# Kernel optimization log

Measured on AMD Instinct MI355X. Metric: run time of the kernel, lower is better.

The kernel has to match this reference:

```python
"""Hybrid streaming-encoder trunk: DEPTH layers, each
  x += 1/2 * postnorm(SwiGLU(prenorm(x)))                       (macaron FFN #1)
  x += postnorm(W_o( sig(g_A)*P_A(GLU(S5(u))) + sig(g_B)*P_B(ChunkAttn(q,k,v)) ))
  x += 1/2 * postnorm(SwiGLU(prenorm(x)))                       (macaron FFN #2)
where u, q, k, v, g_A, g_B all come from ONE combined input projection of the
prenormed residual stream. All mixing is chunk-causal with CHUNK=64.
Input x: (BATCH, SEQ, D_MODEL) float32. Output: (BATCH, SEQ, D_MODEL).
"""
import math
import jax, jax.numpy as jnp
from jax import lax

D_MODEL = 1024
BATCH = 16
SEQ = 4096
DEPTH = 4

CHUNK = 64
SSM_WIDTH = D_MODEL // 2
SSM_GROUP = 16
SSM_GROUPS = SSM_WIDTH // SSM_GROUP
SSM_STATE = 64
DT_MIN = 1e-3
DT_MAX = 1e-1
ATT_WIDTH = D_MODEL // 2
ATT_HEAD_DIM = 64
ATT_HEADS = ATT_WIDTH // ATT_HEAD_DIM
LEFT_CHUNKS = 8
BAND = (LEFT_CHUNKS + 1) * CHUNK
MAX_REL = 128
N_REL = 2 * MAX_REL + 1
D_FF = ((8 * D_MODEL // 3 + 127) // 128) * 128
IN_WIDTH = SSM_WIDTH + 3 * ATT_WIDTH + 2 * D_MODEL
RMS_EPS = 1e-6
MASK_VALUE = -1e30


def rmsnorm(x, g):
    xf = x.astype(jnp.float32)
    y = xf * lax.rsqrt(jnp.mean(xf * xf, axis=-1, keepdims=True) + RMS_EPS)
    return (y * g.astype(jnp.float32)).astype(x.dtype)


def swiglu(h, w_gate, w_up, w_down):
    return (jax.nn.silu(h @ w_gate) * (h @ w_up)) @ w_down


def s5_scan(u, lam_re, lam_im, log_dt, b_re, b_im, c_re, c_im, d_skip):
    """u: (B,S,SSM_WIDTH). Complex diagonal SSM per group, ZOH discretised.
    lam_*: (G,P); log_dt: (G,); b_*: (G,P,H); c_*: (G,H,P); d_skip: (G,H)."""
    dtype = u.dtype
    bsz, seq, _ = u.shape
    f32 = jnp.float32
    uf = u.astype(f32).reshape(bsz, seq, SSM_GROUPS, SSM_GROUP)
    lr, li = lam_re.astype(f32), lam_im.astype(f32)
    dt = jnp.exp(log_dt.astype(f32))[:, None]
    mag = jnp.exp(lr * dt)
    ang = li * dt
    ab_re, ab_im = mag * jnp.cos(ang), mag * jnp.sin(ang)
    nr, ni = ab_re - 1.0, ab_im
    den = lr * lr + li * li
    f_re = (nr * lr + ni * li) / den
    f_im = (ni * lr - nr * li) / den
    br, bi = b_re.astype(f32), b_im.astype(f32)
    bb_re = f_re[..., None] * br - f_im[..., None] * bi
    bb_im = f_re[..., None] * bi + f_im[..., None] * br
    bu_re = jnp.einsum('bsgh,gph->bsgp', uf, bb_re)
    bu_im = jnp.einsum('bsgh,gph->bsgp', uf, bb_im)
    a_re = jnp.broadcast_to(ab_re, (1, seq, SSM_GROUPS, SSM_STATE))
    a_im = jnp.broadcast_to(ab_im, (1, seq, SSM_GROUPS, SSM_STATE))

    def combine(left, right):
        la_re, la_im, lb_re, lb_im = left
        ra_re, ra_im, rb_re, rb_im = right
        return (ra_re * la_re - ra_im * la_im,
                ra_re * la_im + ra_im * la_re,
                ra_re * lb_re - ra_im * lb_im + rb_re,
                ra_re * lb_im + ra_im * lb_re + rb_im)

    _, _, s_re, s_im = lax.associative_scan(combine, (a_re, a_im, bu_re, bu_im), axis=1)
    y = (jnp.einsum('bsgp,ghp->bsgh', s_re, c_re.astype(f32))
         - jnp.einsum('bsgp,ghp->bsgh', s_im, c_im.astype(f32))
         + d_skip.astype(f32) * uf)
    return y.reshape(bsz, seq, SSM_WIDTH).astype(dtype)


def chunk_attention(q, k, v, rel_bias):
    """q,k,v: (B,S,H,Dh); rel_bias: (H,N_REL). Each chunk attends to itself
    and the previous LEFT_CHUNKS chunks. Returns (B,S,H*Dh)."""
    bsz, seq = q.shape[0], q.shape[1]
    n_chunks = seq // CHUNK
    pad = LEFT_CHUNKS * CHUNK
    kp = jnp.pad(k, ((0, 0), (pad, 0), (0, 0), (0, 0)))
    vp = jnp.pad(v, ((0, 0), (pad, 0), (0, 0), (0, 0)))
    qc = q.reshape(bsz, n_chunks, CHUNK, ATT_HEADS, ATT_HEAD_DIM).transpose(1, 0, 2, 3, 4)
    rel = (jnp.arange(CHUNK)[:, None] + pad) - jnp.arange(BAND)[None, :]
    rel_idx = jnp.clip(rel, -MAX_REL, MAX_REL) + MAX_REL
    bias = rel_bias.astype(jnp.float32)[:, rel_idx]
    scale = ATT_HEAD_DIM ** -0.5

    def one_chunk(args):
        c, q_blk = args
        start = c * CHUNK
        k_band = lax.dynamic_slice_in_dim(kp, start, BAND, axis=1)
        v_band = lax.dynamic_slice_in_dim(vp, start, BAND, axis=1)
        s = jnp.einsum('bqhd,bkhd->bhqk', q_blk, k_band).astype(jnp.float32) * scale + bias
        valid = (start - pad + jnp.arange(BAND)) >= 0
        s = jnp.where(valid, s, MASK_VALUE)
        p = jax.nn.softmax(s, axis=-1).astype(v.dtype)
        return jnp.einsum('bhqk,bkhd->bqhd', p, v_band)

    out = lax.map(one_chunk, (jnp.arange(n_chunks), qc))
    return out.transpose(1, 0, 2, 3, 4).reshape(bsz, seq, ATT_WIDTH)


def hybrid_mixer(h, w_in, lam_re, lam_im, log_dt, b_re, b_im, c_re, c_im, d_skip,
                 w_glu_val, w_glu_gate, w_out_ssm, rel_bias, w_out_att, w_o):
    bsz, seq, _ = h.shape
    proj = h @ w_in
    o1 = SSM_WIDTH
    o2 = o1 + ATT_WIDTH
    o3 = o2 + ATT_WIDTH
    o4 = o3 + ATT_WIDTH
    o5 = o4 + D_MODEL
    u, q, k, v, g_a, g_b = jnp.split(proj, [o1, o2, o3, o4, o5], axis=-1)
    y_a = jax.nn.gelu(s5_scan(u, lam_re, lam_im, log_dt, b_re, b_im, c_re, c_im, d_skip))
    y_a = ((y_a @ w_glu_val) * jax.nn.sigmoid(y_a @ w_glu_gate)) @ w_out_ssm
    hs = (bsz, seq, ATT_HEADS, ATT_HEAD_DIM)
    y_b = chunk_attention(q.reshape(hs), k.reshape(hs), v.reshape(hs), rel_bias) @ w_out_att
    merged = jax.nn.sigmoid(g_a) * y_a + jax.nn.sigmoid(g_b) * y_b
    return merged @ w_o


def setup_inputs(seed: int = 0) -> dict:
    key = jax.random.key(seed)
    ks = jax.random.split(key, 20)
    f32 = jnp.float32
    L, G, P, H = DEPTH, SSM_GROUPS, SSM_STATE, SSM_GROUP

    def nrm(k, shape, scale):
        return jax.random.normal(k, shape, f32) * scale

    x = jax.random.normal(ks[0], (BATCH, SEQ, D_MODEL), f32)
    norm_gains = 1.0 + nrm(ks[1], (L, 6, D_MODEL), 0.05)
    ffn_w_gate = nrm(ks[2], (L, 2, D_MODEL, D_FF), D_MODEL ** -0.5)
    ffn_w_up = nrm(ks[3], (L, 2, D_MODEL, D_FF), D_MODEL ** -0.5)
    ffn_w_down = nrm(ks[4], (L, 2, D_FF, D_MODEL), D_FF ** -0.5)
    w_in = nrm(ks[5], (L, D_MODEL, IN_WIDTH), D_MODEL ** -0.5)
    lam_re = -0.5 + nrm(ks[6], (L, G, P), 0.01)
    lam_im = jnp.pi * jnp.arange(P, dtype=f32) + nrm(ks[7], (L, G, P), 0.01)
    log_dt = math.log(DT_MIN) + jax.random.uniform(ks[8], (L, G), f32) * (math.log(DT_MAX) - math.log(DT_MIN))
    b_re = nrm(ks[9], (L, G, P, H), (2 * H) ** -0.5)
    b_im = nrm(ks[10], (L, G, P, H), (2 * H) ** -0.5)
    c_re = nrm(ks[11], (L, G, H, P), P ** -0.5)
    c_im = nrm(ks[12], (L, G, H, P), P ** -0.5)
    d_skip = nrm(ks[13], (L, G, H), 1.0)
    w_glu_val = nrm(ks[14], (L, SSM_WIDTH, SSM_WIDTH), SSM_WIDTH ** -0.5)
    w_glu_gate = nrm(ks[15], (L, SSM_WIDTH, SSM_WIDTH), SSM_WIDTH ** -0.5)
    w_out_ssm = nrm(ks[16], (L, SSM_WIDTH, D_MODEL), SSM_WIDTH ** -0.5)
    rel_bias = nrm(ks[17], (L, ATT_HEADS, N_REL), 0.1)
    w_out_att = nrm(ks[18], (L, ATT_WIDTH, D_MODEL), ATT_WIDTH ** -0.5)
    w_o = nrm(ks[19], (L, D_MODEL, D_MODEL), D_MODEL ** -0.5)
    return {"x": x, "norm_gains": norm_gains, "ffn_w_gate": ffn_w_gate,
            "ffn_w_up": ffn_w_up, "ffn_w_down": ffn_w_down, "w_in": w_in,
            "lam_re": lam_re, "lam_im": lam_im, "log_dt": log_dt,
            "b_re": b_re, "b_im": b_im, "c_re": c_re, "c_im": c_im,
            "d_skip": d_skip, "w_glu_val": w_glu_val, "w_glu_gate": w_glu_gate,
            "w_out_ssm": w_out_ssm, "rel_bias": rel_bias, "w_out_att": w_out_att,
            "w_o": w_o}


def reference(x, norm_gains, ffn_w_gate, ffn_w_up, ffn_w_down, w_in,
              lam_re, lam_im, log_dt, b_re, b_im, c_re, c_im, d_skip,
              w_glu_val, w_glu_gate, w_out_ssm, rel_bias, w_out_att, w_o):
    for l in range(DEPTH):
        g = norm_gains[l]
        f1 = swiglu(rmsnorm(x, g[0]), ffn_w_gate[l, 0], ffn_w_up[l, 0], ffn_w_down[l, 0])
        x = x + 0.5 * rmsnorm(f1, g[1])
        m = hybrid_mixer(rmsnorm(x, g[2]), w_in[l], lam_re[l], lam_im[l], log_dt[l],
                         b_re[l], b_im[l], c_re[l], c_im[l], d_skip[l],
                         w_glu_val[l], w_glu_gate[l], w_out_ssm[l],
                         rel_bias[l], w_out_att[l], w_o[l])
        x = x + rmsnorm(m, g[3])
        f2 = swiglu(rmsnorm(x, g[4]), ffn_w_gate[l, 1], ffn_w_up[l, 1], ffn_w_down[l, 1])
        x = x + 0.5 * rmsnorm(f2, g[5])
    return x
```

## Files before the change

kernel.hip:

```cpp
#include <hip/hip_runtime.h>
#include <hip/hip_cooperative_groups.h>
#include <cstdio>
#include <cstdint>
namespace cg = cooperative_groups;

#define LAS __attribute__((address_space(3)))
#define GAS __attribute__((address_space(1)))
typedef unsigned short bf16_t;
typedef short bf16x8 __attribute__((ext_vector_type(8)));
typedef short s16x4 __attribute__((ext_vector_type(4)));
typedef float f32x4 __attribute__((ext_vector_type(4)));
typedef float f32x2 __attribute__((ext_vector_type(2)));
typedef float f32x16 __attribute__((ext_vector_type(16)));
typedef unsigned u32x4 __attribute__((ext_vector_type(4)));
typedef unsigned u32x2 __attribute__((ext_vector_type(2)));
typedef __bf16 bf2_t __attribute__((ext_vector_type(2)));
#define DI __device__ __forceinline__

constexpr int NTOK = 65536, DM = 1024, FF = 2816, NL = 4, NGRP = 32, SEQ = 4096;
constexpr float RMS_EPS = 1e-6f;
constexpr int NTHREADS = 512, NWAVES = 8;
constexpr int LDS_MAIN = 131072, LDS_BYTES = LDS_MAIN + 16;
#ifndef REP_GEMM
#define REP_GEMM 1
#endif
#ifndef REP_SYNC
#define REP_SYNC 1
#endif
#ifndef REP_EW
#define REP_EW 0
#endif
#ifndef REP_PRO
#define REP_PRO 1
#endif
#ifndef REP_CARRY
#define REP_CARRY 1
#endif
#ifndef REP_BUILD
#define REP_BUILD 1
#endif
#define GSYNC() do { _Pragma("unroll 1") for (int rs_ = 0; rs_ < REP_SYNC; ++rs_) xcd_barrier(xbar, wave); } while (0)
#ifndef REP_ATTN
#define REP_ATTN 1
#endif

constexpr size_t SZ_WGU = (size_t)5632 * 1024 * 2, SZ_WD = (size_t)1024 * 2816 * 2, SZ_WIN = (size_t)4096 * 1024 * 2;
constexpr size_t SZ_WGL = (size_t)1024 * 512 * 2, SZ_WOUT = (size_t)1024 * 1024 * 2, SZ_WO = (size_t)1024 * 1024 * 2;
constexpr size_t OFF_WGU = 0;
constexpr size_t OFF_WD = OFF_WGU + 8 * SZ_WGU;
constexpr size_t OFF_WIN = OFF_WD + 8 * SZ_WD;
constexpr size_t OFF_WGL = OFF_WIN + 4 * SZ_WIN;
constexpr size_t OFF_WOUT = OFF_WGL + 4 * SZ_WGL;
constexpr size_t OFF_WO = OFF_WOUT + 4 * SZ_WOUT;
constexpr size_t SZ_PW1 = (size_t)65 * 64 * 2 * 4;
constexpr size_t SZ_BB1 = (size_t)64 * 16 * 2 * 4;
constexpr size_t SZ_KE1 = (size_t)64 * 256 * 4;
constexpr size_t OFF_PW = OFF_WO + 4 * SZ_WO;
constexpr size_t OFF_BB = OFF_PW + 128 * SZ_PW1;
constexpr size_t OFF_KERN = OFF_BB + 128 * SZ_BB1;
constexpr size_t OFF_W1 = OFF_KERN + 128 * SZ_KE1;
constexpr size_t OFF_W2 = OFF_W1 + (size_t)32 * 256 * 1024 * 2;
constexpr size_t OFF_XN = OFF_W2 + (size_t)32 * 1024 * 1152 * 2;
constexpr size_t OFF_M1 = OFF_XN + (size_t)NTOK * 1024 * 2;
constexpr size_t OFF_SSP = OFF_M1 + (size_t)NTOK * 1024 * 2;
constexpr size_t OFF_RS = OFF_SSP + (size_t)64 * NTOK * 4;
constexpr size_t OFF_OV = OFF_RS + (size_t)NTOK * 4;
constexpr size_t OFF_H = OFF_OV;
constexpr size_t OFF_U = OFF_OV;
constexpr size_t OFF_Q = OFF_U + (size_t)32 * 1024 * 1152 * 2;
constexpr size_t OFF_K = OFF_Q + (size_t)NTOK * 512 * 2;
constexpr size_t OFF_VT = OFF_K + (size_t)NTOK * 512 * 2;
constexpr size_t OFF_SB = OFF_VT + (size_t)NTOK * 512 * 2;
constexpr size_t OFF_S = OFF_SB + (size_t)NTOK * 1024 * 2;
constexpr size_t OV_MIX = OFF_S + (size_t)32 * 1024 * 128 * 4 - OFF_OV;
constexpr size_t OV_FFN = (size_t)NTOK * 2816 * 2;
constexpr size_t OFF_BAR = OFF_OV + (OV_MIX > OV_FFN ? OV_MIX : OV_FFN);
constexpr size_t BAR_BYTES = 16384;
constexpr size_t WS_END = OFF_BAR + BAR_BYTES;

DI const char* uni_ptr(const char* p) { const unsigned long long v = (unsigned long long)p; const unsigned lo = __builtin_amdgcn_readfirstlane((unsigned)v), hi = __builtin_amdgcn_readfirstlane((unsigned)(v >> 32)); return (const char*)(((unsigned long long)hi << 32) | lo); }
DI int opaque_tid(int wave_s) { int t = wave_s * 64 + (int)__builtin_amdgcn_mbcnt_hi(~0u, __builtin_amdgcn_mbcnt_lo(~0u, 0u)); asm volatile("" : "+v"(t)); return t; }
DI unsigned pk2(float a, float b) { f32x2 v = {a, b}; bf2_t r = __builtin_convertvector(v, bf2_t); return __builtin_bit_cast(unsigned, r); }
DI float bflo(unsigned u) { return __uint_as_float(u << 16); }
DI float bfhi(unsigned u) { return __uint_as_float(u & 0xffff0000u); }
DI float shx(float v, int lane, int o) { return __int_as_float(__builtin_amdgcn_ds_bpermute((lane ^ o) << 2, __float_as_int(v))); }
DI float wave_sum(float v, int lane) {
#pragma unroll
    for (int o = 1; o < 64; o <<= 1) v += shx(v, lane, o);
    return v;
}
DI float fsigmoid(float x) { return __builtin_amdgcn_rcpf(1.f + __expf(-x)); }
DI float fsilu(float x) { return x * fsigmoid(x); }
DI float fgelu_tanh(float x) { return x * fsigmoid(1.5957691216f * (x + 0.044715f * x * x * x)); }
DI u32x4 pack8(const f32x4 a, const f32x4 b) { u32x4 w; w.x = pk2(a[0], a[1]); w.y = pk2(a[2], a[3]); w.z = pk2(b[0], b[1]); w.w = pk2(b[2], b[3]); return w; }
DI void unpack8(const u32x4 w, f32x4& a, f32x4& b) { a = (f32x4){bflo(w.x), bfhi(w.x), bflo(w.y), bfhi(w.y)}; b = (f32x4){bflo(w.z), bfhi(w.z), bflo(w.w), bfhi(w.w)}; }


#define XB_TMO      128
#define XB_XCNT(j)  (256  + 64 * (j))
#define XB_XSUB(j)  (1280 + 64 * (j))
#define XB_XGEN(j)  (2304 + 64 * (j))
#define XB_TOP      3328
#define XB_TOPGEN   3392
#define XCD_BAR_WORDS 3456
#define XB_SPIN_CAP (1u << 20)
DI unsigned xb_ld(unsigned* p)              { return __hip_atomic_load(p, __ATOMIC_RELAXED, __HIP_MEMORY_SCOPE_AGENT); }
DI unsigned xb_add(unsigned* p, unsigned v) { return __hip_atomic_fetch_add(p, v, __ATOMIC_RELAXED, __HIP_MEMORY_SCOPE_AGENT); }
DI unsigned xb_xcc_id() { return (unsigned)__builtin_amdgcn_s_getreg((3 << 11) | 20) & 0xFu; }
#define XB_SPIN(cond, bar) do { unsigned _sp = 0; while (cond) { __builtin_amdgcn_s_sleep(1); \
    if ((++_sp & 255u) == 0u) { if (xb_ld(&(bar)[XB_TMO])) break; if (_sp > XB_SPIN_CAP) { atomicAdd(&(bar)[XB_TMO], 1u); break; } } } } while (0)
struct XcdBarrier { unsigned* bar; unsigned x; volatile LAS unsigned* st; };
DI void xcd_barrier_complete(unsigned* bar, unsigned x, unsigned& nloc, unsigned& nx) {
    const unsigned G = gridDim.x;
    unsigned sum, cnt, mine, sp = 0u;
    for (;;) {
        sum = 0u; cnt = 0u; mine = 0u;
#pragma unroll
        for (unsigned j = 0; j < 16; ++j) { const unsigned c = xb_ld(&bar[XB_XCNT(j)]); sum += c; cnt += (c > 0u) ? 1u : 0u; mine = (j == x) ? c : mine; }
        if (sum == G) break;
        __builtin_amdgcn_s_sleep(1);
        if ((++sp & 255u) == 0u) { if (xb_ld(&bar[XB_TMO])) break; if (sp > XB_SPIN_CAP) { atomicAdd(&bar[XB_TMO], 1u); break; } }
    }
    nloc = mine > 0u ? mine : 1u; nx = cnt > 0u ? cnt : 1u;
}
DI void xcd_barrier(const XcdBarrier& b, int wave_s) {
    asm volatile("s_waitcnt vmcnt(0)" ::: "memory");
    __syncthreads();
    if (opaque_tid(wave_s) == 0) {
        unsigned* bar = b.bar;
        __builtin_amdgcn_s_waitcnt(0);
        unsigned nloc = b.st[0], nx = b.st[1];
        if (nloc == 0u) { xcd_barrier_complete(bar, b.x, nloc, nx); b.st[0] = nloc; b.st[1] = nx; }
        const unsigned old = xb_add(&bar[XB_XSUB(b.x)], 1u);
        const unsigned gen = old / nloc;
        if (old + 1u == (gen + 1u) * nloc) {
            __builtin_amdgcn_fence(__ATOMIC_RELEASE, "agent");
            asm volatile("s_waitcnt vmcnt(0)" ::: "memory");
            const unsigned og = xb_add(&bar[XB_TOP], 1u);
            const unsigned tg = og / nx;
            if (og + 1u == (tg + 1u) * nx) xb_add(&bar[XB_TOPGEN], 1u);
            else XB_SPIN(xb_ld(&bar[XB_TOPGEN]) == tg, bar);
            __builtin_amdgcn_fence(__ATOMIC_ACQUIRE, "agent");
            xb_add(&bar[XB_XGEN(b.x)], 1u);
            asm volatile("s_waitcnt vmcnt(0)" ::: "memory");
        } else {
            XB_SPIN(xb_ld(&bar[XB_XGEN(b.x)]) == gen, bar);
            __builtin_amdgcn_fence(__ATOMIC_ACQUIRE, "agent");
            asm volatile("s_waitcnt vmcnt(0)" ::: "memory");
        }
    }
    __syncthreads();
}

namespace pg8 {
constexpr int BM = 256, BK = 64, HALF = 128, HTB = HALF * BK * 2, STAGE_BYTES = 8 * HTB, NXCD = 8, WGM = 8;
DI int lds_byte(int r, int c) { const int st = (r >> 4) * 2 + (c >> 5), rr = r & 15, cc = c & 31, ob = rr * 64 + cc * 2; return st * 1024 + (ob ^ (((ob >> 9) & 1) << 5)); }
DI void stage_rc(int b, int& R, int& C) { const int st = b / 1024, sb = b % 1024, swz = sb ^ (((sb >> 9) & 1) << 5); R = (st >> 1) * 16 + swz / 64; C = (st & 1) * 32 + (swz % 64) / 2; }
DI int perm32(int rho) { const int n = rho >> 4, i = rho & 15; return 8 * (i >> 2) + 4 * n + (i & 3); }

struct Unit { int pm, pn, pb; };
struct Gemm { const char* A; const char* B; int lda, ldb; size_t a_pm, a_pb, b_pn, b_pb; int nt0, ntstep; };
struct Order {
    int nM, nN, nB, nwg, G, c, mode;
    DI void init(int nM_, int nN_, int nB_, int mode_, int G_, int c_) { nM = nM_; nN = nN_; nB = nB_; mode = mode_; nwg = nM * nN * nB; G = G_; c = c_; }
    DI bool next(int i, Unit& u) const {
        const long L = (long)i * G + c; if (L >= nwg) return false;
        if (mode == 0) {
            int wgid = (int)L; { const int q = nwg / NXCD, r = nwg % NXCD, xcd = wgid % NXCD, off = wgid / NXCD; wgid = (xcd < r ? xcd * (q + 1) : r * (q + 1) + (xcd - r) * q) + off; }
            const int nig = WGM * nN, gid = wgid / nig, fm = gid * WGM, gsz = (nM - fm) < WGM ? (nM - fm) : WGM;
            u.pm = fm + ((wgid % nig) % gsz); u.pn = (wgid % nig) / gsz; u.pb = 0;
        } else {
            const int per = nM * nN, l = (int)L; u.pb = l / per; const int rem = l % per; u.pm = rem / nN; int pn = rem % nN;
            if (mode == 2 && (i & 1)) pn = nN - 1 - pn;
            u.pn = pn;
        }
        u.pm = __builtin_amdgcn_readfirstlane(u.pm); u.pn = __builtin_amdgcn_readfirstlane(u.pn); u.pb = __builtin_amdgcn_readfirstlane(u.pb);
        return true;
    }
};

template <class Epi>
DI void gemm_phase(LAS unsigned char* lds, const Gemm g, const Order& S, const Epi& E, int wave_s) {
    const int tid = opaque_tid(wave_s);
    const int wid = __builtin_amdgcn_readfirstlane(tid >> 6), lane = tid & 63, wr = wid >> 2, wc = wid & 3, fr = lane & 15, fq = lane >> 4;
    unsigned voffA[2], voffB[2];
#pragma unroll
    for (int i = 0; i < 2; ++i) { int R, C; stage_rc(tid * 16 + i * 8192, R, C); const int Rb = (R & ~31) + perm32(R & 31);
        voffA[i] = (unsigned)(R * g.lda + C) * 2u; voffB[i] = (unsigned)(Rb * g.ldb + C) * 2u; }
    const size_t kstep = (size_t)(BK * 2);
    const size_t hstepA = (size_t)HALF * g.lda * 2, hstepB = (size_t)HALF * g.ldb * 2;
    const unsigned ldsw = (unsigned)wid * 1024u;
    const int aoff = lds_byte(wr * 64 + fr, fq * 8), boff = lds_byte(wc * 32 + fr, fq * 8);
#define PG8_SA(b, h) (((b) * 2 + (h)) * HTB)
#define PG8_SB(b, h) ((4 + (b) * 2 + (h)) * HTB)
#define PG8_STAGE(bufoff, gbase, voff) do { _Pragma("unroll") for (int _i = 0; _i < 2; ++_i) \
        __builtin_amdgcn_global_load_lds((const unsigned*)((const char*)(gbase) + (voff)[_i]), (LAS unsigned*)(lds + (bufoff) + ldsw + _i * 8192), 16, 0, 0); } while (0)
#define PG8_LDA(dst, b, h) do { _Pragma("unroll") for (int m = 0; m < 4; ++m) _Pragma("unroll") for (int k = 0; k < 2; ++k) dst[m][k] = *(const LAS bf16x8*)(lds + PG8_SA(b, h) + aoff + m * 2048 + k * 1024); } while (0)
#define PG8_LDB(dst, b, h) do { _Pragma("unroll") for (int n = 0; n < 2; ++n) _Pragma("unroll") for (int k = 0; k < 2; ++k) dst[n][k] = *(const LAS bf16x8*)(lds + PG8_SB(b, h) + boff + n * 2048 + k * 1024); } while (0)
#define PG8_MMA(ai, bj, At, Bt) do { __builtin_amdgcn_s_setprio(1); _Pragma("unroll") for (int m = 0; m < 4; ++m) _Pragma("unroll") for (int n = 0; n < 2; ++n) _Pragma("unroll") for (int k = 0; k < 2; ++k) \
        acc[ai][bj][m][n] = __builtin_amdgcn_mfma_f32_16x16x32_bf16(Bt[n][k], At[m][k], acc[ai][bj][m][n], 0, 0, 0); __builtin_amdgcn_s_setprio(0); } while (0)
#define PG8_WAIT_V(n) asm volatile("s_waitcnt vmcnt(" #n ")" ::: "memory")
#define PG8_WAIT_L(n) asm volatile("s_waitcnt lgkmcnt(" #n ")" ::: "memory")
// ... 33 lines not shown
            PG8_WAIT_V(8); PG8_WAIT_L(0); PG8_BAR; PG8_MMA(0, 0, At, B0); PG8_MMA(0, 1, At, B1); PG8_BAR; PG8_SCHED;
            PG8_LDA(At, 0, 1); PG8_STAGE(PG8_SB(0, 0), b2, voffB); PG8_STAGE(PG8_SB(0, 1), b2 + hstepB, voffB); PG8_STAGE(PG8_SA(0, 0), a2, voffA);
            PG8_WAIT_V(8); PG8_WAIT_L(0); PG8_BAR; PG8_MMA(1, 0, At, B0); PG8_MMA(1, 1, At, B1); PG8_BAR; PG8_SCHED;
            PG8_LDB(B0, 1, 0); PG8_LDB(B1, 1, 1); PG8_SCHED; PG8_LDA(At, 1, 0); PG8_STAGE(PG8_SA(0, 1), a2 + hstepA, voffA);
            PG8_WAIT_V(8); PG8_WAIT_L(0); PG8_BAR; PG8_MMA(0, 0, At, B0); PG8_MMA(0, 1, At, B1); PG8_BAR; PG8_SCHED;
            PG8_LDA(At, 1, 1); PG8_STAGE(PG8_SB(1, 0), b3, voffB); PG8_STAGE(PG8_SB(1, 1), b3 + hstepB, voffB); PG8_STAGE(PG8_SA(1, 0), a3, voffA);
            PG8_WAIT_V(8); PG8_WAIT_L(0); PG8_BAR; PG8_MMA(1, 0, At, B0); PG8_MMA(1, 1, At, B1); PG8_BAR; PG8_SCHED;
        }
        if (wr == 0) PG8_BAR;
        E(acc, cur, wr, wc, fr, fq);
        if (!has_next) break;
#pragma unroll
        for (int a = 0; a < 2; ++a)
#pragma unroll
            for (int b = 0; b < 2; ++b)
#pragma unroll
                for (int m = 0; m < 4; ++m)
#pragma unroll
                    for (int n = 0; n < 2; ++n) acc[a][b][m][n] = (f32x4){0.f, 0.f, 0.f, 0.f};
        cur = nxt; cA = nA; cB = nB; ++ui;
        if (wr == 1) PG8_BAR;
    }
    PG8_WAIT_V(0);
    PG8_BAR;
#undef PG8_SA
#undef PG8_SB
#undef PG8_STAGE
#undef PG8_LDA
#undef PG8_LDB
#undef PG8_MMA
#undef PG8_WAIT_V
#undef PG8_WAIT_L
#undef PG8_BAR
#undef PG8_SCHED
}
}
using pg8::Unit;
typedef f32x4 AccT[2][2][4][2];

template <int ACT> struct EpiGated {
    static constexpr bool HAS_MID = false; static constexpr int TMID = -1;
    bf16_t* O; int ldc; const float* rs;
    DI void mid(AccT&, const Unit&, int, int, int, int) const {}
    DI void operator()(const AccT& acc, const Unit& u, int wr, int wc, int fr, int fq) const {
        const int row0 = u.pm * 256 + wr * 64 + fr, col0 = u.pn * 128 + wc * 32 + 8 * fq;
#pragma unroll
        for (int ai = 0; ai < 2; ++ai)
#pragma unroll
            for (int m = 0; m < 4; ++m) {
                f32x4 o[2]; const float rv = rs ? ((const GAS float*)rs)[row0 + ai * 128 + m * 16] : 1.f;
#pragma unroll
                for (int n = 0; n < 2; ++n)
#pragma unroll
                    for (int e = 0; e < 4; ++e) { const float a = acc[ai][0][m][n][e] * rv, b = acc[ai][1][m][n][e] * rv; o[n][e] = ACT == 0 ? fsilu(a) * b : a * fsigmoid(b); }
                *(GAS u32x4*)(O + (size_t)(row0 + ai * 128 + m * 16) * ldc + col0) = pack8(o[0], o[1]);
            }
    }
};
struct EpiDown {
    static constexpr bool HAS_MID = false; static constexpr int TMID = -1;
    bf16_t* O; float* ssp;
    DI void mid(AccT&, const Unit&, int, int, int, int) const {}
    DI void operator()(const AccT& acc, const Unit& u, int wr, int wc, int fr, int fq) const {
        const int row0 = u.pm * 256 + wr * 64 + fr, col0 = u.pn * 256 + wc * 32 + 8 * fq;
#pragma unroll
        for (int ai = 0; ai < 2; ++ai)
#pragma unroll
            for (int m = 0; m < 4; ++m) {
                const int row = row0 + ai * 128 + m * 16; float ss = 0.f;
#pragma unroll
                for (int bj = 0; bj < 2; ++bj) {
                    const f32x4 v0 = acc[ai][bj][m][0], v1 = acc[ai][bj][m][1];
                    ss += (v0[0] * v0[0] + v0[1] * v0[1]) + (v0[2] * v0[2] + v0[3] * v0[3]) + (v1[0] * v1[0] + v1[1] * v1[1]) + (v1[2] * v1[2] + v1[3] * v1[3]);
                    *(GAS u32x4*)(O + (size_t)row * 1024 + col0 + bj * 128) = pack8(v0, v1);
                }
                ((GAS float*)ssp)[(size_t)(u.pn * 16 + wc * 4 + fq) * NTOK + row] = ss;
            }
    }
};
struct EpiWin {
    static constexpr bool HAS_MID = false; static constexpr int TMID = -1;
    bf16_t *U, *Q, *K, *VT, *R, *SB; const float* rs;
    DI void mid(AccT&, const Unit&, int, int, int, int) const {}
    DI void operator()(AccT& acc, const Unit& u, int wr, int wc, int fr, int fq) const {
        const int row0 = u.pm * 256 + wr * 64 + fr, pn = u.pn;
#pragma unroll
        for (int ai = 0; ai < 2; ++ai)
#pragma unroll
            for (int m = 0; m < 4; ++m) { const float rv = ((const GAS float*)rs)[row0 + ai * 128 + m * 16];
#pragma unroll
                for (int bj = 0; bj < 2; ++bj) { acc[ai][bj][m][0] *= rv; acc[ai][bj][m][1] *= rv; } }
        if (pn < 2) {
#pragma unroll
            for (int ai = 0; ai < 2; ++ai)
#pragma unroll
                for (int m = 0; m < 4; ++m) { const int row = row0 + ai * 128 + m * 16, bc = row >> 6, j = row & 63;
#pragma unroll
                    for (int bj = 0; bj < 2; ++bj) { const int c = pn * 256 + bj * 128 + wc * 32 + 8 * fq, gi = c >> 4, h0 = c & 15;
                        *(GAS u32x4*)(U + ((size_t)gi * 1024 + bc) * 1152 + 128 + j * 16 + h0) = pack8(acc[ai][bj][m][0], acc[ai][bj][m][1]); } }
        } else if (pn < 6) {
            bf16_t* O = pn < 4 ? Q : K; const int cb = (pn & 1) * 256 + wc * 32 + 8 * fq;
#pragma unroll
            for (int ai = 0; ai < 2; ++ai)
#pragma unroll
                for (int m = 0; m < 4; ++m) { const int row = row0 + ai * 128 + m * 16;
#pragma unroll
                    for (int bj = 0; bj < 2; ++bj) *(GAS u32x4*)(O + (size_t)row * 512 + cb + bj * 128) = pack8(acc[ai][bj][m][0], acc[ai][bj][m][1]); }
        } else if (pn < 8) {
#pragma unroll
            for (int ai = 0; ai < 2; ++ai)
#pragma unroll
                for (int m = 0; m < 4; ++m) { const int row = row0 + ai * 128 + m * 16, b = row >> 12, s = row & 4095;
#pragma unroll
                    for (int bj = 0; bj < 2; ++bj) { const int c = (pn - 6) * 256 + bj * 128 + wc * 32 + 8 * fq, hd = c >> 6, d0 = c & 63;
                        GAS bf16_t* o = (GAS bf16_t*)(VT + (((size_t)b * 8 + hd) * 64 + d0) * 4096 + s);
                        const u32x4 w = pack8(acc[ai][bj][m][0], acc[ai][bj][m][1]);
                        o[0 * 4096] = (bf16_t)(w.x & 0xffff); o[1 * 4096] = (bf16_t)(w.x >> 16); o[2 * 4096] = (bf16_t)(w.y & 0xffff); o[3 * 4096] = (bf16_t)(w.y >> 16);
                        o[4 * 4096] = (bf16_t)(w.z & 0xffff); o[5 * 4096] = (bf16_t)(w.z >> 16); o[6 * 4096] = (bf16_t)(w.w & 0xffff); o[7 * 4096] = (bf16_t)(w.w >> 16); } }
        } else {
            const int cb = (pn - 8) * 128 + wc * 32 + 8 * fq;
#pragma unroll
            for (int ai = 0; ai < 2; ++ai)
#pragma unroll
                for (int m = 0; m < 4; ++m) { const int row = row0 + ai * 128 + m * 16; f32x4 r[2], sb[2];
#pragma unroll
                    for (int n = 0; n < 2; ++n)
#pragma unroll
                        for (int e = 0; e < 4; ++e) { const float sa = fsigmoid(acc[ai][0][m][n][e]), sbv = fsigmoid(acc[ai][1][m][n][e]); sb[n][e] = sbv; r[n][e] = sa * __builtin_amdgcn_rcpf(sbv); }
                    *(GAS u32x4*)(R + (size_t)row * 1024 + cb) = pack8(r[0], r[1]);
                    *(GAS u32x4*)(SB + (size_t)row * 1024 + cb) = pack8(sb[0], sb[1]); }
        }
    }
};
struct EpiS {
    static constexpr bool HAS_MID = false; static constexpr int TMID = -1;
    float* S;
    DI void mid(AccT&, const Unit&, int, int, int, int) const {}
    DI void operator()(const AccT& acc, const Unit& u, int wr, int wc, int fr, int fq) const {
        const int row0 = u.pm * 256 + wr * 64 + fr, col0 = wc * 32 + 8 * fq;
#pragma unroll
        for (int ai = 0; ai < 2; ++ai)
#pragma unroll
            for (int m = 0; m < 4; ++m) { GAS float* o = (GAS float*)(S + ((size_t)u.pb * 1024 + row0 + ai * 128 + m * 16) * 128 + col0);
                *(f32x4*)o = acc[ai][0][m][0]; *(GAS f32x4*)(o + 4) = acc[ai][0][m][1]; }
    }
};
struct EpiY {
    static constexpr bool HAS_MID = false; static constexpr int TMID = -1;
    bf16_t* YA;
    DI void mid(AccT&, const Unit&, int, int, int, int) const {}
    DI void operator()(const AccT& acc, const Unit& u, int wr, int wc, int fr, int fq) const {
        const int row0 = u.pm * 256 + wr * 64 + fr;
#pragma unroll
        for (int ai = 0; ai < 2; ++ai)
#pragma unroll
            for (int m = 0; m < 4; ++m) { const int row = row0 + ai * 128 + m * 16;
#pragma unroll
                for (int bj = 0; bj < 2; ++bj) { const int c = u.pn * 256 + bj * 128 + wc * 32 + 8 * fq, t = c >> 4, h0 = c & 15; f32x4 o[2];
#pragma unroll
                    for (int n = 0; n < 2; ++n)
#pragma unroll
                        for (int e = 0; e < 4; ++e) o[n][e] = fgelu_tanh(acc[ai][bj][m][n][e]);
                    *(GAS u32x4*)(YA + ((size_t)row * 64 + t) * 512 + u.pb * 16 + h0) = pack8(o[0], o[1]); } }
    }
};
struct EpiMerge {
    static constexpr bool HAS_MID = true; static constexpr int TMID = 8;
    const bf16_t *R, *SB; bf16_t* O; int wave_s;
    DI void scale(AccT& acc, const Unit& u, int, int, int, int, const bf16_t* P) const {
        const int t_ = opaque_tid(wave_s), wid = __builtin_amdgcn_readfirstlane(t_ >> 6), ln = t_ & 63, wr = wid >> 2, wc = wid & 3, fr = ln & 15, fq = ln >> 4;
        const int row0 = u.pm * 256 + wr * 64 + fr, col0 = u.pn * 256 + wc * 32 + 8 * fq;
#pragma unroll
        for (int ai = 0; ai < 2; ++ai)
#pragma unroll
            for (int m = 0; m < 4; ++m)
#pragma unroll
                for (int bj = 0; bj < 2; ++bj) { const u32x4 w = *(const GAS u32x4*)(P + (size_t)(row0 + ai * 128 + m * 16) * 1024 + col0 + bj * 128); f32x4 a, b; unpack8(w, a, b);
                    acc[ai][bj][m][0] *= a; acc[ai][bj][m][1] *= b; }
    }
    DI void mid(AccT& acc, const Unit& u, int wr, int wc, int fr, int fq) const { scale(acc, u, wr, wc, fr, fq, R); }
    DI void operator()(AccT& acc, const Unit& u, int wr, int wc, int fr, int fq) const {
// ... 148 lines not shown
DI void ew_rows(unsigned char* ws, float* outp, const float* xin, bool first, bool last, float coef, const float* gpost, int rbeg, int rend, int lane) {
    const bf16_t* M1 = (const bf16_t*)(ws + OFF_M1); const float* ssp = (const float*)(ws + OFF_SSP); bf16_t* XB = (bf16_t*)(ws + OFF_XN); float* RS = (float*)(ws + OFF_RS);
    for (int r0 = rbeg; r0 < rend; r0 += 4) {
        f32x4 ssv = {0.f, 0.f, 0.f, 0.f};
        u32x2 xr[4][4], mr[4][4]; f32x4 xf[4][4];
        if (first) {
#pragma unroll
            for (int q = 0; q < 4; ++q)
#pragma unroll
                for (int j = 0; j < 4; ++j) xf[q][j] = *(const GAS f32x4*)(xin + (size_t)(r0 + q) * 1024 + j * 256 + lane * 4);
        } else {
            ssv = *(const GAS f32x4*)(ssp + (size_t)lane * NTOK + r0);
#pragma unroll
            for (int q = 0; q < 4; ++q)
#pragma unroll
                for (int j = 0; j < 4; ++j) { xr[q][j] = *(const GAS u32x2*)(XB + (size_t)(r0 + q) * 1024 + j * 256 + lane * 4); mr[q][j] = *(const GAS u32x2*)(M1 + (size_t)(r0 + q) * 1024 + j * 256 + lane * 4); }
        }
#pragma unroll
        for (int q = 0; q < 4; ++q) {
            const int row = r0 + q;
            f32x4 v[4];
            if (first) {
#pragma unroll
                for (int j = 0; j < 4; ++j) v[j] = xf[q][j];
            } else {
                const float rstd = __builtin_amdgcn_rsqf(wave_sum(ssv[q], lane) * (1.f / 1024.f) + RMS_EPS) * coef;
#pragma unroll
                for (int j = 0; j < 4; ++j) {
                    const u32x2 xw = xr[q][j], w = mr[q][j];
                    const f32x4 gp = *(const GAS f32x4*)(gpost + j * 256 + lane * 4);
                    const f32x4 xv = {bflo(xw.x), bfhi(xw.x), bflo(xw.y), bfhi(xw.y)};
                    const f32x4 mv = {bflo(w.x), bfhi(w.x), bflo(w.y), bfhi(w.y)};
                    v[j] = xv + gp * mv * rstd;
                }
            }
            if (last) {
#pragma unroll
                for (int j = 0; j < 4; ++j) *(GAS f32x4*)(outp + (size_t)row * 1024 + j * 256 + lane * 4) = v[j];
            } else {
                float ss = 0.f;
#pragma unroll
                for (int j = 0; j < 4; ++j) ss += (v[j][0] * v[j][0] + v[j][1] * v[j][1]) + (v[j][2] * v[j][2] + v[j][3] * v[j][3]);
                const float rstd2 = __builtin_amdgcn_rsqf(wave_sum(ss, lane) * (1.f / 1024.f) + RMS_EPS);
                if (lane == 0) ((GAS float*)RS)[row] = rstd2;
#pragma unroll
                for (int j = 0; j < 4; ++j) { u32x2 w; w.x = pk2(v[j][0], v[j][1]); w.y = pk2(v[j][2], v[j][3]);
                    *(GAS u32x2*)(XB + (size_t)row * 1024 + j * 256 + lane * 4) = w; }
            }
        }
    }
}
DI void ew_phase(const Params& P, bool first, bool last, float coef, const float* gpost, int wave_s) {
    const int tid_ = opaque_tid(wave_s), lane = tid_ & 63, wave = __builtin_amdgcn_readfirstlane(tid_ >> 6);
    const int gw = blockIdx.x * NWAVES + wave, NGW = gridDim.x * NWAVES;
    const int rpw = (NTOK / 4 + NGW - 1) / NGW * 4;
    const int rbeg = gw * rpw, rend = (rbeg + rpw) < NTOK ? (rbeg + rpw) : NTOK;
    ew_rows(P.ws, P.out, P.in[I_X], first, last, coef, gpost, rbeg, rend, lane);
}

DI void carry_phase(const Params& P, int l, int wave_s) {
    const int tid_ = opaque_tid(wave_s), lane = tid_ & 63, wave = __builtin_amdgcn_readfirstlane(tid_ >> 6);
    unsigned char* ws = P.ws;
    const float* gPW = (const float*)(ws + OFF_PW) + (size_t)l * 32 * (65 * 64 * 2);
    const float* S = (const float*)(ws + OFF_S); bf16_t* U = (bf16_t*)(ws + OFF_U);
    const int gw = blockIdx.x * NWAVES + wave, NGW = gridDim.x * NWAVES;
    for (int task = gw; task < 512; task += NGW) {
        const int g = task >> 4, b = task & 15, p = lane;
        const float ar = gPW[((size_t)g * 65 + 64) * 128 + p * 2], ai = gPW[((size_t)g * 65 + 64) * 128 + p * 2 + 1];
        float xr = 0.f, xi = 0.f;
        const GAS float* sp = (const GAS float*)(S + ((size_t)g * 1024 + b * 64) * 128); GAS bf16_t* up = (GAS bf16_t*)(U + ((size_t)g * 1024 + b * 64) * 1152);
#pragma unroll 8
        for (int c = 0; c < 64; ++c) {
            up[(size_t)c * 1152 + p] = (bf16_t)(pk2(xr, 0.f) & 0xffff); up[(size_t)c * 1152 + 64 + p] = (bf16_t)(pk2(xi, 0.f) & 0xffff);
            const float sr = sp[c * 128 + p], si = sp[c * 128 + 64 + p];
            const float nr = ar * xr - ai * xi + sr, ni = ar * xi + ai * xr + si;
            xr = nr; xi = ni;
        }
    }
}

DI int crow(int reg, int h) { return (reg & 3) + 8 * (reg >> 2) + 4 * h; }
#define MFMA32(a, b, c) __builtin_amdgcn_mfma_f32_32x32x16_bf16((a), (b), (c), 0, 0, 0)
DI bf16x8 pack_step(const f32x16& x, int s) {
    u32x4 p; p.x = pk2(x[8 * s], x[8 * s + 1]); p.y = pk2(x[8 * s + 2], x[8 * s + 3]); p.z = pk2(x[8 * s + 4], x[8 * s + 5]); p.w = pk2(x[8 * s + 6], x[8 * s + 7]);
    return __builtin_bit_cast(bf16x8, p);
}
#define ATTN_STEP(KT, BUF, KREG, VREG) \
            { LAS unsigned char* kb = kbuf + BUF * 9216; LAS unsigned char* vb = vbuf + BUF * 8704; \
            *(LAS u32x4*)(kb + lr * 144 + lsg * 16) = KREG; \
            { u32x2 a; a.x = VREG.x; a.y = VREG.y; u32x2 c; c.x = VREG.z; c.y = VREG.w; \
              *(LAS u32x2*)(vb + lr * 136 + lsg * 16) = a; *(LAS u32x2*)(vb + lr * 136 + lsg * 16 + 8) = c; } \
            __syncthreads(); \
            if (KT + 2 <= kthi) { KREG = *(const GAS u32x4*)(kgp + (size_t)(KT + 2) * 64 * 512); VREG = *(const GAS u32x4*)(vgp + (KT + 2) * 64); } \
            if (KT + 8 >= cc && KT <= cc) { \
                f32x16 s0, s1; \
_Pragma("unroll") \
                for (int i = 0; i < 16; ++i) { s0[i] = 0.f; s1[i] = 0.f; } \
_Pragma("unroll") \
                for (int ks = 0; ks < 4; ++ks) { \
                    const bf16x8 k0 = *(const LAS bf16x8*)(kb + n * 144 + ks * 32 + gq * 16), k1 = *(const LAS bf16x8*)(kb + (32 + n) * 144 + ks * 32 + gq * 16); \
                    s0 = MFMA32(k0, Qf[ks], s0); s1 = MFMA32(k1, Qf[ks], s1); \
                } \
                const int delta = cc - (KT); \
                if (delta < 3) { const int base = 64 * delta + qh * 32 + n + 128; \
_Pragma("unroll") \
                    for (int i = 0; i < 16; ++i) { const int key = crow(i, gq); int i0 = base - key, i1 = base - key - 32; \
                        i0 = i0 > 256 ? 256 : i0; i1 = i1 > 256 ? 256 : i1; i0 = i0 < 0 ? 0 : i0; i1 = i1 < 0 ? 0 : i1; \
                        s0[i] += bth[i0]; s1[i] += bth[i1]; } \
                } \
                float mx = s0[0]; \
_Pragma("unroll") \
                for (int i = 1; i < 16; ++i) mx = fmaxf(mx, s0[i]); \
_Pragma("unroll") \
                for (int i = 0; i < 16; ++i) mx = fmaxf(mx, s1[i]); \
                mx = fmaxf(mx, shx(mx, lane, 32)); \
                const float mnew = fmaxf(mrun, mx), alpha = __builtin_amdgcn_exp2f(mrun - mnew); mrun = mnew; \
                float ps = 0.f; \
_Pragma("unroll") \
                for (int i = 0; i < 16; ++i) { s0[i] = __builtin_amdgcn_exp2f(s0[i] - mnew); s1[i] = __builtin_amdgcn_exp2f(s1[i] - mnew); ps += s0[i] + s1[i]; } \
                lrun = lrun * alpha + ps; \
_Pragma("unroll") \
                for (int i = 0; i < 16; ++i) { O0[i] *= alpha; O1[i] *= alpha; } \
_Pragma("unroll") \
                for (int kg = 0; kg < 2; ++kg) \
_Pragma("unroll") \
                    for (int s = 0; s < 2; ++s) { \
                        const bf16x8 Pf = pack_step(kg == 0 ? s0 : s1, s); \
                        const LAS unsigned char* v0 = vb + n * 136 + 64 * kg + 32 * s + 8 * gq; \
                        const s16x4 lo0 = *(const LAS s16x4*)(v0), hi0 = *(const LAS s16x4*)(v0 + 16); \
// ... 48 lines not shown
            w1.x = pk2(O1[4 * g4] * inv, O1[4 * g4 + 1] * inv); w1.y = pk2(O1[4 * g4 + 2] * inv, O1[4 * g4 + 3] * inv);
            *(GAS u32x2*)(op + 8 * g4) = w0; *(GAS u32x2*)(op + 32 + 8 * g4) = w1;
        }
        __syncthreads();
    }
}

__global__ void __launch_bounds__(NTHREADS, 2) mk_fwd(Params P) {
    extern __shared__ __attribute__((aligned(16))) unsigned char lds_raw[];
    LAS unsigned char* lds = (LAS unsigned char*)lds_raw;
    cg::grid_group grid = cg::this_grid();
    const int tid = threadIdx.x, lane = tid & 63, wave = __builtin_amdgcn_readfirstlane(tid >> 6);
    const int G = gridDim.x, bx = blockIdx.x;
    unsigned char* ws = P.ws;
    const int gw = bx * NWAVES + wave, NGW = G * NWAVES;
    volatile LAS unsigned* xst = (volatile LAS unsigned*)(lds + LDS_MAIN);
    if (tid == 0) { xst[0] = 0u; xst[1] = 0u; }
    __syncthreads();
    XcdBarrier xbar; xbar.bar = (unsigned*)(ws + OFF_BAR); xbar.x = xb_xcc_id(); xbar.st = xst;
    if (tid == 0) (void)xb_add(&xbar.bar[XB_XCNT(xbar.x)], 1u);

    {
        _Pragma("unroll 1") for (int rp_ = 0; rp_ < REP_PRO; ++rp_) {
        for (int lg = bx; lg < 128; lg += G) s5_tables(P, lds, lg);
        __syncthreads();
        LAS float* scr = (LAS float*)(lds + wave * 8704);
        for (int it = gw; it < 4 * 11776; it += NGW) {
            const int l = it / 11776; int r = it - l * 11776;
            if (r < 6 * 1408) {
                const int which = r / 1408, f = which & 1, kind = which >> 1; r -= which * 1408;
                bf16_t* wgu = (bf16_t*)(ws + OFF_WGU + (size_t)(l * 2 + f) * SZ_WGU);
                const float* gk = P.in[I_GAINS] + (size_t)(l * 6 + 4 * f) * 1024;
                if (kind == 0) cvt_item(P.in[I_WGATE] + (size_t)(l * 2 + f) * 1024 * 2816, 1024, 2816, wgu, 1024, 0, 1, scr, r, lane, gk);
                else if (kind == 1) cvt_item(P.in[I_WUP] + (size_t)(l * 2 + f) * 1024 * 2816, 1024, 2816, wgu, 1024, 0, 2, scr, r, lane, gk);
                else cvt_item(P.in[I_WDOWN] + (size_t)(l * 2 + f) * 2816 * 1024, 2816, 1024, (bf16_t*)(ws + OFF_WD + (size_t)(l * 2 + f) * SZ_WD), 2816, 0, 0, scr, r, lane);
                continue;
            }
            r -= 6 * 1408;
            if (r < 2048) { cvt_item(P.in[I_WIN] + (size_t)l * 1024 * 4096, 1024, 4096, (bf16_t*)(ws + OFF_WIN + (size_t)l * SZ_WIN), 1024, 0, 3, scr, r, lane, P.in[I_GAINS] + (size_t)(l * 6 + 2) * 1024); continue; }
            r -= 2048;
            if (r < 256) { const int gsel = r >> 7; r &= 127;
                cvt_item(P.in[gsel ? I_GLUG : I_GLUV] + (size_t)l * 512 * 512, 512, 512, (bf16_t*)(ws + OFF_WGL + (size_t)l * SZ_WGL), 512, 0, 1 + gsel, scr, r, lane); continue; }
            r -= 256;
            if (r < 512) { const int osel = r >> 8; r &= 255;
                cvt_item(P.in[osel ? I_OATT : I_OSSM] + (size_t)l * 512 * 1024, 512, 1024, (bf16_t*)(ws + OFF_WOUT + (size_t)l * SZ_WOUT), 1024, osel * 512, 0, scr, r, lane); continue; }
            r -= 512;
            cvt_item(P.in[I_WO] + (size_t)l * 1024 * 1024, 1024, 1024, (bf16_t*)(ws + OFF_WO + (size_t)l * SZ_WO), 1024, 0, 0, scr, r, lane);
        }
        __syncthreads();
        }
        ew_phase(P, true, false, 0.f, nullptr, wave);
        __syncthreads();
    }
    grid.sync();

    for (int step = 0; step < 12; ++step) {
        const int l = step / 3, s = step % 3;
        unsigned char* ws = P.ws; asm volatile("" : "+s"(ws));
        pg8::Gemm gfin;
        if (s != 1) {
            const int f = s >> 1;
            pg8::Gemm g{(const char*)(ws + OFF_XN), (const char*)(ws + OFF_WGU + (size_t)(l * 2 + f) * SZ_WGU), 1024, 1024, (size_t)256 * 1024 * 2, 0, (size_t)256 * 1024 * 2, 0, 16, 0};
            pg8::Order S; S.init(256, 22, 1, 0, G, bx);
            EpiGated<0> E{(bf16_t*)(ws + OFF_H), 2816, (const float*)(ws + OFF_RS)};
            _Pragma("unroll 1") for (int rep_ = 0; rep_ < REP_GEMM; ++rep_) pg8::gemm_phase(lds, g, S, E, wave);
            GSYNC();
            gfin = pg8::Gemm{(const char*)(ws + OFF_H), (const char*)(ws + OFF_WD + (size_t)(l * 2 + f) * SZ_WD), 2816, 2816, (size_t)256 * 2816 * 2, 0, (size_t)256 * 2816 * 2, 0, 44, 0};
        } else {
            {
                pg8::Gemm g{(const char*)(ws + OFF_XN), (const char*)(ws + OFF_WIN + (size_t)l * SZ_WIN), 1024, 1024, (size_t)256 * 1024 * 2, 0, (size_t)256 * 1024 * 2, 0, 16, 0};
                pg8::Order S; S.init(256, 16, 1, 0, G, bx);
                EpiWin E{(bf16_t*)(ws + OFF_U), (bf16_t*)(ws + OFF_Q), (bf16_t*)(ws + OFF_K), (bf16_t*)(ws + OFF_VT), (bf16_t*)(ws + OFF_M1), (bf16_t*)(ws + OFF_SB), (const float*)(ws + OFF_RS)};
                _Pragma("unroll 1") for (int rep_ = 0; rep_ < REP_GEMM; ++rep_) pg8::gemm_phase(lds, g, S, E, wave);
            }
            GSYNC();
            {
                pg8::Gemm g{(const char*)(ws + OFF_U) + 256, (const char*)(ws + OFF_W1), 1152, 1024, (size_t)256 * 1152 * 2, (size_t)1024 * 1152 * 2, 0, (size_t)256 * 1024 * 2, 16, 0};
                pg8::Order S; S.init(4, 1, 32, 1, G, bx);
                EpiS E{(float*)(ws + OFF_S)};
                _Pragma("unroll 1") for (int rep_ = 0; rep_ < REP_GEMM; ++rep_) pg8::gemm_phase(lds, g, S, E, wave);
                __syncthreads();
                _Pragma("unroll 1") for (int rep_ = 0; rep_ < REP_ATTN; ++rep_) attn_phase(P, l, lds, wave);
            }
            GSYNC();
            _Pragma("unroll 1") for (int rc_ = 0; rc_ < REP_CARRY; ++rc_) carry_phase(P, l, wave);
            GSYNC();
            {
                pg8::Gemm g{(const char*)(ws + OFF_U), (const char*)(ws + OFF_W2), 1152, 1152, (size_t)256 * 1152 * 2, (size_t)1024 * 1152 * 2, (size_t)256 * 1152 * 2, (size_t)1024 * 1152 * 2, 6, 4};
                pg8::Order S; S.init(4, 4, 32, 2, G, bx);
                EpiY E{(bf16_t*)(ws + OFF_Q)};
                _Pragma("unroll 1") for (int rep_ = 0; rep_ < REP_GEMM; ++rep_) pg8::gemm_phase(lds, g, S, E, wave);
            }
            GSYNC();
            {
                pg8::Gemm g{(const char*)(ws + OFF_Q), (const char*)(ws + OFF_WGL + (size_t)l * SZ_WGL), 512, 512, (size_t)256 * 512 * 2, 0, (size_t)256 * 512 * 2, 0, 8, 0};
                pg8::Order S; S.init(256, 4, 1, 0, G, bx);
                EpiGated<1> E{(bf16_t*)P.out, 1024, nullptr};
                _Pragma("unroll 1") for (int rep_ = 0; rep_ < REP_GEMM; ++rep_) pg8::gemm_phase(lds, g, S, E, wave);
            }
            GSYNC();
            {
                pg8::Gemm g{(const char*)P.out, (const char*)(ws + OFF_WOUT + (size_t)l * SZ_WOUT), 1024, 1024, (size_t)256 * 1024 * 2, 0, (size_t)256 * 1024 * 2, 0, 16, 0};
                pg8::Order S; S.init(256, 4, 1, 0, G, bx);
                EpiMerge E{(const bf16_t*)(ws + OFF_M1), (const bf16_t*)(ws + OFF_SB), (bf16_t*)(ws + OFF_K), wave};
                _Pragma("unroll 1") for (int rep_ = 0; rep_ < REP_GEMM; ++rep_) pg8::gemm_phase(lds, g, S, E, wave);
            }
            GSYNC();
            gfin = pg8::Gemm{(const char*)(ws + OFF_K), (const char*)(ws + OFF_WO + (size_t)l * SZ_WO), 1024, 1024, (size_t)256 * 1024 * 2, 0, (size_t)256 * 1024 * 2, 0, 16, 0};
        }
        {
            pg8::Order S; S.init(256, 4, 1, 0, G, bx);
            EpiDown E{(bf16_t*)(ws + OFF_M1), (float*)(ws + OFF_SSP)};
            _Pragma("unroll 1") for (int rep_ = 0; rep_ < REP_GEMM; ++rep_) pg8::gemm_phase(lds, gfin, S, E, wave);
        }
        GSYNC();
        {
            const float* gains = P.in[I_GAINS];
            ew_phase(P, false, step == 11, s == 1 ? 1.f : 0.5f, gains + (size_t)(2 * step + 1) * 1024, wave);
            if (s == 0) { _Pragma("unroll 1") for (int rb_ = 0; rb_ < REP_BUILD; ++rb_) build_w12(P, l, wave); }
        }
        if (step != 11) GSYNC();
    }
}

extern "C" void kernel_launch(void* const* d_in, const int* in_sizes, int n_in, void* d_out, int out_size, void* d_ws, size_t ws_size, hipStream_t stream) {
    static int grid = 0;
    if (grid == 0) {
        if (n_in != 20 || out_size != NTOK * DM || ws_size < WS_END) { fprintf(stderr, "kernel_launch: unexpected shapes: n_in %d out %d ws %zu (need %zu)\n", n_in, out_size, ws_size, (size_t)WS_END); grid = -1; return; }
        int dev = 0, cus = 0, per_cu = 0;
        hipGetDevice(&dev);
        hipDeviceGetAttribute(&cus, hipDeviceAttributeMultiprocessorCount, dev);
        if (hipFuncSetAttribute((const void*)mk_fwd, hipFuncAttributeMaxDynamicSharedMemorySize, LDS_BYTES) != hipSuccess) { fprintf(stderr, "kernel_launch: hipFuncSetAttribute failed\n"); grid = -1; return; }
        if (hipOccupancyMaxActiveBlocksPerMultiprocessor(&per_cu, (const void*)mk_fwd, NTHREADS, LDS_BYTES) != hipSuccess || per_cu < 1) { fprintf(stderr, "kernel_launch: occupancy query failed (%d)\n", per_cu); per_cu = 1; }
        (void)hipGetLastError();
        grid = cus * per_cu;
    }
    if (grid < 0) return;
    if (hipMemsetAsync((char*)d_ws + OFF_BAR, 0, BAR_BYTES, stream) != hipSuccess) { fprintf(stderr, "kernel_launch: memset failed\n"); return; }
    Params p{};
    for (int i = 0; i < 20; ++i) p.in[i] = (const float*)d_in[i];
    p.out = (float*)d_out; p.ws = (unsigned char*)d_ws;
    void* args[] = {&p};
    hipError_t e = hipLaunchCooperativeKernel((const void*)mk_fwd, dim3(grid), dim3(NTHREADS), args, LDS_BYTES, stream);
    if (e != hipSuccess) fprintf(stderr, "cooperative launch failed: %s (grid %d)\n", hipGetErrorString(e), grid);
}
```

Before: 14.15 ms.

## Use per-XCD local barriers between row-local phases and cheapen sigmoid epilogues

Adds a per-XCD counter barrier (vx_barrier) and uses it instead of the grid-wide barrier wherever the data dependency stays within row blocks owned by the same XCD. Blocks record their XCC id first, and the local path is enabled only when the grid is 256 blocks and the mapping is consistent; otherwise it falls back to the global barrier. The ew_phase row mapping is permuted so row ownership matches the XCD grouping. Separately, the sigmoid-based epilogues share one reciprocal between pairs of values using exp2, and the SSM carry scan prefetches 32 steps of inputs into registers. Correctness depends on every dependency being XCD-local, and the spin loop has a timeout that could silently break synchronisation.

Measured after the change: 14.02 ms. About the same (-1.0%).

```diff
diff --git a/kernel.hip b/kernel.hip
--- a/kernel.hip
+++ b/kernel.hip
@@ -75,7 +75,7 @@
 constexpr size_t OV_MIX = OFF_S + (size_t)32 * 1024 * 128 * 4 - OFF_OV;
 constexpr size_t OV_FFN = (size_t)NTOK * 2816 * 2;
 constexpr size_t OFF_BAR = OFF_OV + (OV_MIX > OV_FFN ? OV_MIX : OV_FFN);
-constexpr size_t BAR_BYTES = 16384;
+constexpr size_t BAR_BYTES = 32768;
 constexpr size_t WS_END = OFF_BAR + BAR_BYTES;
 
 DI const char* uni_ptr(const char* p) { const unsigned long long v = (unsigned long long)p; const unsigned lo = __builtin_amdgcn_readfirstlane((unsigned)v), hi = __builtin_amdgcn_readfirstlane((unsigned)(v >> 32)); return (const char*)(((unsigned long long)hi << 32) | lo); }
@@ -148,6 +148,20 @@
             __builtin_amdgcn_fence(__ATOMIC_ACQUIRE, "agent");
             asm volatile("s_waitcnt vmcnt(0)" ::: "memory");
         }
+    }
+    __syncthreads();
+}
+
+DI void vx_barrier(unsigned* cnt, unsigned target, int wave_s) {
+    asm volatile("s_waitcnt vmcnt(0)" ::: "memory");
+    __syncthreads();
+    if (opaque_tid(wave_s) == 0) {
+        __builtin_amdgcn_s_waitcnt(0);
+        (void)xb_add(cnt, 1u);
+        unsigned sp = 0u;
+        while (xb_ld(cnt) < target) { __builtin_amdgcn_s_sleep(1); if (++sp > (1u << 22)) break; }
+        __builtin_amdgcn_fence(__ATOMIC_ACQUIRE, "agent");
+        asm volatile("s_waitcnt vmcnt(0)" ::: "memory");
     }
     __syncthreads();
 }
@@ -287,7 +301,12 @@
 #pragma unroll
                 for (int n = 0; n < 2; ++n)
 #pragma unroll
-                    for (int e = 0; e < 4; ++e) { const float a = acc[ai][0][m][n][e] * rv, b = acc[ai][1][m][n][e] * rv; o[n][e] = ACT == 0 ? fsilu(a) * b : a * fsigmoid(b); }
+                    for (int e = 0; e < 4; e += 2) {
+                        const float a0 = acc[ai][0][m][n][e] * rv, b0 = acc[ai][1][m][n][e] * rv, a1 = acc[ai][0][m][n][e + 1] * rv, b1 = acc[ai][1][m][n][e + 1] * rv;
+                        const float g0 = ACT == 0 ? a0 : b0, g1 = ACT == 0 ? a1 : b1;
+                        const float x0 = 1.f + __builtin_amdgcn_exp2f(fminf(-1.4426950408889634f * g0, 57.f)), x1 = 1.f + __builtin_amdgcn_exp2f(fminf(-1.4426950408889634f * g1, 57.f));
+                        const float q = __builtin_amdgcn_rcpf(x0 * x1), s0 = q * x1, s1 = q * x0;
+                        o[n][e] = (ACT == 0 ? a0 * b0 : a0) * s0; o[n][e + 1] = (ACT == 0 ? a1 * b1 : a1) * s1; }
                 *(GAS u32x4*)(O + (size_t)(row0 + ai * 128 + m * 16) * ldc + col0) = pack8(o[0], o[1]);
             }
     }
@@ -361,7 +380,9 @@
 #pragma unroll
                     for (int n = 0; n < 2; ++n)
 #pragma unroll
-                        for (int e = 0; e < 4; ++e) { const float sa = fsigmoid(acc[ai][0][m][n][e]), sbv = fsigmoid(acc[ai][1][m][n][e]); sb[n][e] = sbv; r[n][e] = sa * __builtin_amdgcn_rcpf(sbv); }
+                        for (int e = 0; e < 4; ++e) {
+                            const float ea = __builtin_amdgcn_exp2f(fminf(-1.4426950408889634f * acc[ai][0][m][n][e], 57.f)), eb = __builtin_amdgcn_exp2f(fminf(-1.4426950408889634f * acc[ai][1][m][n][e], 57.f));
+                            const float pa = 1.f + ea, pb = 1.f + eb, q = __builtin_amdgcn_rcpf(pa * pb); sb[n][e] = q * pa; r[n][e] = q * pb * pb; }
                     *(GAS u32x4*)(R + (size_t)row * 1024 + cb) = pack8(r[0], r[1]);
                     *(GAS u32x4*)(SB + (size_t)row * 1024 + cb) = pack8(sb[0], sb[1]); }
         }
@@ -616,7 +637,8 @@
 }
 DI void ew_phase(const Params& P, bool first, bool last, float coef, const float* gpost, int wave_s) {
     const int tid_ = opaque_tid(wave_s), lane = tid_ & 63, wave = __builtin_amdgcn_readfirstlane(tid_ >> 6);
-    const int gw = blockIdx.x * NWAVES + wave, NGW = gridDim.x * NWAVES;
+    const int vb = gridDim.x == 256 ? ((int)(blockIdx.x & 7) * 32 + (int)(blockIdx.x >> 3)) : (int)blockIdx.x;
+    const int gw = vb * NWAVES + wave, NGW = gridDim.x * NWAVES;
     const int rpw = (NTOK / 4 + NGW - 1) / NGW * 4;
     const int rbeg = gw * rpw, rend = (rbeg + rpw) < NTOK ? (rbeg + rpw) : NTOK;
     ew_rows(P.ws, P.out, P.in[I_X], first, last, coef, gpost, rbeg, rend, lane);
@@ -633,12 +655,17 @@
         const float ar = gPW[((size_t)g * 65 + 64) * 128 + p * 2], ai = gPW[((size_t)g * 65 + 64) * 128 + p * 2 + 1];
         float xr = 0.f, xi = 0.f;
         const GAS float* sp = (const GAS float*)(S + ((size_t)g * 1024 + b * 64) * 128); GAS bf16_t* up = (GAS bf16_t*)(U + ((size_t)g * 1024 + b * 64) * 1152);
-#pragma unroll 8
-        for (int c = 0; c < 64; ++c) {
-            up[(size_t)c * 1152 + p] = (bf16_t)(pk2(xr, 0.f) & 0xffff); up[(size_t)c * 1152 + 64 + p] = (bf16_t)(pk2(xi, 0.f) & 0xffff);
-            const float sr = sp[c * 128 + p], si = sp[c * 128 + 64 + p];
-            const float nr = ar * xr - ai * xi + sr, ni = ar * xi + ai * xr + si;
-            xr = nr; xi = ni;
+#pragma unroll
+        for (int c0 = 0; c0 < 64; c0 += 32) {
+            float sr[32], si[32];
+#pragma unroll
+            for (int c = 0; c < 32; ++c) { sr[c] = sp[(c0 + c) * 128 + p]; si[c] = sp[(c0 + c) * 128 + 64 + p]; }
+#pragma unroll
+            for (int c = 0; c < 32; ++c) {
+                up[(size_t)(c0 + c) * 1152 + p] = (bf16_t)(pk2(xr, 0.f) & 0xffff); up[(size_t)(c0 + c) * 1152 + 64 + p] = (bf16_t)(pk2(xi, 0.f) & 0xffff);
+                const float nr = ar * xr - ai * xi + sr[c], ni = ar * xi + ai * xr + si[c];
+                xr = nr; xi = ni;
+            }
         }
     }
 }
@@ -793,8 +820,18 @@
         ew_phase(P, true, false, 0.f, nullptr, wave);
         __syncthreads();
     }
+    if (tid == 0) __hip_atomic_store((unsigned*)(ws + OFF_BAR) + 4096 + bx, xb_xcc_id(), __ATOMIC_RELAXED, __HIP_MEMORY_SCOPE_AGENT);
     grid.sync();
 
+    bool local_ok = (G == 256);
+    if (local_ok) {
+        unsigned* xt = (unsigned*)(ws + OFF_BAR) + 4096;
+        const int ok = (tid < 256) ? (xb_ld(xt + tid) == xb_ld(xt + (tid & 7))) : 1;
+        local_ok = __syncthreads_and(ok) != 0;
+    }
+    unsigned* vxcnt = (unsigned*)(ws + OFF_BAR) + 3456 + 64 * (bx & 7);
+    unsigned vxgen = 0u;
+#define LSYNC() do { if (local_ok) { vxgen += 32u; vx_barrier(vxcnt, vxgen, wave); } else { GSYNC(); } } while (0)
     for (int step = 0; step < 12; ++step) {
         const int l = step / 3, s = step % 3;
         unsigned char* ws = P.ws; asm volatile("" : "+s"(ws));
@@ -805,7 +842,7 @@
             pg8::Order S; S.init(256, 22, 1, 0, G, bx);
             EpiGated<0> E{(bf16_t*)(ws + OFF_H), 2816, (const float*)(ws + OFF_RS)};
             _Pragma("unroll 1") for (int rep_ = 0; rep_ < REP_GEMM; ++rep_) pg8::gemm_phase(lds, g, S, E, wave);
-            GSYNC();
+            LSYNC();
             gfin = pg8::Gemm{(const char*)(ws + OFF_H), (const char*)(ws + OFF_WD + (size_t)(l * 2 + f) * SZ_WD), 2816, 2816, (size_t)256 * 2816 * 2, 0, (size_t)256 * 2816 * 2, 0, 44, 0};
         } else {
             {
@@ -839,14 +876,14 @@
                 EpiGated<1> E{(bf16_t*)P.out, 1024, nullptr};
                 _Pragma("unroll 1") for (int rep_ = 0; rep_ < REP_GEMM; ++rep_) pg8::gemm_phase(lds, g, S, E, wave);
             }
-            GSYNC();
+            LSYNC();
             {
                 pg8::Gemm g{(const char*)P.out, (const char*)(ws + OFF_WOUT + (size_t)l * SZ_WOUT), 1024, 1024, (size_t)256 * 1024 * 2, 0, (size_t)256 * 1024 * 2, 0, 16, 0};
                 pg8::Order S; S.init(256, 4, 1, 0, G, bx);
                 EpiMerge E{(const bf16_t*)(ws + OFF_M1), (const bf16_t*)(ws + OFF_SB), (bf16_t*)(ws + OFF_K), wave};
                 _Pragma("unroll 1") for (int rep_ = 0; rep_ < REP_GEMM; ++rep_) pg8::gemm_phase(lds, g, S, E, wave);
             }
-            GSYNC();
+            LSYNC();
             gfin = pg8::Gemm{(const char*)(ws + OFF_K), (const char*)(ws + OFF_WO + (size_t)l * SZ_WO), 1024, 1024, (size_t)256 * 1024 * 2, 0, (size_t)256 * 1024 * 2, 0, 16, 0};
         }
         {
@@ -854,13 +891,13 @@
             EpiDown E{(bf16_t*)(ws + OFF_M1), (float*)(ws + OFF_SSP)};
             _Pragma("unroll 1") for (int rep_ = 0; rep_ < REP_GEMM; ++rep_) pg8::gemm_phase(lds, gfin, S, E, wave);
         }
-        GSYNC();
+        LSYNC();
         {
             const float* gains = P.in[I_GAINS];
             ew_phase(P, false, step == 11, s == 1 ? 1.f : 0.5f, gains + (size_t)(2 * step + 1) * 1024, wave);
             if (s == 0) { _Pragma("unroll 1") for (int rb_ = 0; rb_ < REP_BUILD; ++rb_) build_w12(P, l, wave); }
         }
-        if (step != 11) GSYNC();
+        if (step != 11) { if (s == 2) LSYNC(); else GSYNC(); }
     }
 }
 
```
